# Kernel tuning notes

Measured on AMD Instinct MI355X. Metric: run time of the kernel, lower is better.

The kernel has to match this reference:

```python
"""Two-layer hybrid causal decoder trunk.

Layer 0 (even): RMSNorm -> one combined input projection whose columns are split
  between (A) a causal multi-scale pooling mixer (4 channel groups, trailing windows
  2/4/8/16, mean minus token, per-group linear map, per-channel scale) and (B) causal
  differential attention (4 heads, two softmax maps per head, learned lambda, partial
  rotary on the first quarter of each q/k head dim, per-head RMS sub-norm); the two
  head-group outputs are concatenated and mixed by one output projection; residual add.
Layer 1 (odd): RMSNorm -> (C) Conformer convolution module (pointwise+GLU, causal
  depthwise conv width 31, LayerNorm over channels, swish, pointwise); residual add.
Every layer: RMSNorm -> squared-ReLU MLP (hidden 4*D_MODEL); residual add.
Final RMSNorm.

Input  x: (BATCH, SEQ, D_MODEL) float32
Output  : (BATCH, SEQ, D_MODEL)
"""
import math
import jax, jax.numpy as jnp
from jax import lax

D_MODEL = 1024
BATCH = 4
SEQ = 8192
DEPTH = 2

N_EVEN = (DEPTH + 1) // 2
N_ODD = DEPTH // 2

POOL_WIDTH = D_MODEL // 2
POOL_WINDOWS = (2, 4, 8, 16)
N_POOL_GROUPS = len(POOL_WINDOWS)
POOL_GROUP = POOL_WIDTH // N_POOL_GROUPS

ATTN_WIDTH = D_MODEL - POOL_WIDTH
DA_HEAD_V = 128
DA_HEADS = ATTN_WIDTH // DA_HEAD_V
DA_HEAD_QK = DA_HEAD_V // 2
ROT_DIM = DA_HEAD_QK // 4
ROPE_THETA = 500000.0
Q_BLOCK = 128

IN_WIDTH = POOL_WIDTH + 3 * ATTN_WIDTH

CONV_WIDTH = D_MODEL
CONV_KERNEL = 31

D_FF = 4 * D_MODEL

RMS_EPS = 1e-6
LN_EPS = 1e-5
SUBLN_EPS = 1e-5


def rmsnorm(x, g, eps=RMS_EPS):
    xf = x.astype(jnp.float32)
    y = xf * lax.rsqrt(jnp.mean(xf * xf, axis=-1, keepdims=True) + eps)
    return (y * g.astype(jnp.float32)).astype(x.dtype)


def layernorm(x, g, b, eps=LN_EPS):
    xf = x.astype(jnp.float32)
    mu = jnp.mean(xf, axis=-1, keepdims=True)
    var = jnp.mean(jnp.square(xf - mu), axis=-1, keepdims=True)
    y = (xf - mu) * lax.rsqrt(var + eps)
    return (y * g.astype(jnp.float32) + b.astype(jnp.float32)).astype(x.dtype)


def rope_tables(S):
    pos = jnp.arange(S, dtype=jnp.float32)
    inv_freq = ROPE_THETA ** (-jnp.arange(0, ROT_DIM, 2, dtype=jnp.float32) / ROT_DIM)
    ang = pos[:, None] * inv_freq[None, :]
    return jnp.cos(ang), jnp.sin(ang)


def rope_partial(x, cos, sin):
    half = ROT_DIM // 2
    xr = x[..., :ROT_DIM].astype(jnp.float32)
    x1, x2 = xr[..., :half], xr[..., half:]
    c = cos[None, :, None, None, :]
    s = sin[None, :, None, None, :]
    rot = jnp.concatenate([x1 * c - x2 * s, x2 * c + x1 * s], axis=-1).astype(x.dtype)
    return jnp.concatenate([rot, x[..., ROT_DIM:]], axis=-1)


def multiscale_pool(u):
    B, S, _ = u.shape
    uf = u.astype(jnp.float32).reshape(B, S, N_POOL_GROUPS, POOL_GROUP)
    cs = jnp.cumsum(uf, axis=1)
    t = jnp.arange(S)
    outs = []
    for g, w in enumerate(POOL_WINDOWS):
        c = cs[:, :, g]
        prev = jnp.pad(c, ((0, 0), (w, 0), (0, 0)))[:, :S]
        cnt = jnp.minimum(t + 1, w).astype(jnp.float32)[None, :, None]
        outs.append((c - prev) / cnt - uf[:, :, g])
    return jnp.stack(outs, axis=2).astype(u.dtype)


def diff_attention(q, k, v, lam):
    B, S = q.shape[:2]
    nb = S // Q_BLOCK
    scale = DA_HEAD_QK ** -0.5
    qb = q.reshape(B, nb, Q_BLOCK, DA_HEADS, 2, DA_HEAD_QK).transpose(1, 0, 2, 3, 4, 5)
    k_pos = jnp.arange(S)

    def one_block(args):
        i, qi = args
        s = jnp.einsum('bqhcd,bkhcd->bhcqk', qi, k,
                       preferred_element_type=jnp.float32) * scale
        q_pos = i * Q_BLOCK + jnp.arange(Q_BLOCK)
        mask = k_pos[None, :] <= q_pos[:, None]
        s = jnp.where(mask, s, -jnp.inf)
        p = jax.nn.softmax(s, axis=-1)
        w = p[:, :, 0] - lam * p[:, :, 1]
        return jnp.einsum('bhqk,bkhe->bqhe', w.astype(v.dtype), v)

    out = lax.map(one_block, (jnp.arange(nb), qb))
    return out.transpose(1, 0, 2, 3, 4).reshape(B, S, DA_HEADS, DA_HEAD_V)


def pool_diff_mixer(h, layer_idx, cos, sin, w_in, pool_w, pool_scale,
                    lam_q1, lam_k1, lam_q2, lam_k2, subln, w_out):
    B, S, _ = h.shape
    z = h @ w_in
    u = z[..., :POOL_WIDTH]
    q = z[..., POOL_WIDTH:POOL_WIDTH + ATTN_WIDTH].reshape(B, S, DA_HEADS, 2, DA_HEAD_QK)
    k = z[..., POOL_WIDTH + ATTN_WIDTH:POOL_WIDTH + 2 * ATTN_WIDTH].reshape(
        B, S, DA_HEADS, 2, DA_HEAD_QK)
    v = z[..., POOL_WIDTH + 2 * ATTN_WIDTH:].reshape(B, S, DA_HEADS, DA_HEAD_V)

    pooled = multiscale_pool(u)
    a_out = jnp.einsum('bsgc,gcd->bsgd', pooled, pool_w).reshape(B, S, POOL_WIDTH)
    a_out = a_out * pool_scale

    q = rope_partial(q, cos, sin)
    k = rope_partial(k, cos, sin)
    lambda_init = 0.8 - 0.6 * math.exp(-0.3 * layer_idx)
    lam = (jnp.exp(jnp.sum(lam_q1.astype(jnp.float32) * lam_k1.astype(jnp.float32)))
           - jnp.exp(jnp.sum(lam_q2.astype(jnp.float32) * lam_k2.astype(jnp.float32)))
           + lambda_init)
    o = diff_attention(q, k, v, lam)
    o = rmsnorm(o, subln, SUBLN_EPS) * (1.0 - lambda_init)
    b_out = o.reshape(B, S, ATTN_WIDTH)

    return jnp.concatenate([a_out, b_out.astype(a_out.dtype)], axis=-1) @ w_out


def conformer_conv(h, pw1_w, pw1_b, dw_w, dw_b, ln_g, ln_b, pw2_w, pw2_b):
    a = h @ pw1_w + pw1_b
    g = a[..., :CONV_WIDTH] * jax.nn.sigmoid(a[..., CONV_WIDTH:])
    y = lax.conv_general_dilated(
        g, dw_w[:, None, :].astype(g.dtype), window_strides=(1,),
        padding=((CONV_KERNEL - 1, 0),),
        dimension_numbers=('NWC', 'WIO', 'NWC'),
        feature_group_count=CONV_WIDTH) + dw_b
    y = jax.nn.silu(layernorm(y, ln_g, ln_b))
    return y @ pw2_w + pw2_b


def sq_relu_mlp(h, w_up, w_down):
    return jnp.square(jax.nn.relu(h @ w_up)) @ w_down


def setup_inputs(seed: int = 0) -> dict:
    key = jax.random.key(seed)
    ks = iter(jax.random.split(key, 32))

    def nrm(shape, scale):
        return jax.random.normal(next(ks), shape, jnp.float32) * scale

    def gain(shape):
        return 1.0 + nrm(shape, 0.05)

    return {
        "x": nrm((BATCH, SEQ, D_MODEL), 1.0),
        "mix_norm": gain((DEPTH, D_MODEL)),
        "mlp_norm": gain((DEPTH, D_MODEL)),
        "w_up": nrm((DEPTH, D_MODEL, D_FF), D_MODEL ** -0.5),
        "w_down": nrm((DEPTH, D_FF, D_MODEL), D_FF ** -0.5),
        "final_norm": gain((D_MODEL,)),
        "w_in": nrm((N_EVEN, D_MODEL, IN_WIDTH), D_MODEL ** -0.5),
        "pool_w": nrm((N_EVEN, N_POOL_GROUPS, POOL_GROUP, POOL_GROUP), POOL_GROUP ** -0.5),
        "pool_scale": gain((N_EVEN, POOL_WIDTH)),
        "lam_q1": nrm((N_EVEN, DA_HEAD_QK), 0.1),
        "lam_k1": nrm((N_EVEN, DA_HEAD_QK), 0.1),
        "lam_q2": nrm((N_EVEN, DA_HEAD_QK), 0.1),
        "lam_k2": nrm((N_EVEN, DA_HEAD_QK), 0.1),
        "subln": gain((N_EVEN, DA_HEAD_V)),
        "w_out": nrm((N_EVEN, D_MODEL, D_MODEL), D_MODEL ** -0.5),
        "conv_pw1_w": nrm((N_ODD, D_MODEL, 2 * CONV_WIDTH), D_MODEL ** -0.5),
        "conv_pw1_b": nrm((N_ODD, 2 * CONV_WIDTH), 0.02),
        "conv_dw_w": nrm((N_ODD, CONV_KERNEL, CONV_WIDTH), CONV_KERNEL ** -0.5),
        "conv_dw_b": nrm((N_ODD, CONV_WIDTH), 0.02),
        "conv_ln_g": gain((N_ODD, CONV_WIDTH)),
        "conv_ln_b": nrm((N_ODD, CONV_WIDTH), 0.02),
        "conv_pw2_w": nrm((N_ODD, CONV_WIDTH, D_MODEL), CONV_WIDTH ** -0.5),
        "conv_pw2_b": nrm((N_ODD, D_MODEL), 0.02),
    }


def reference(x, mix_norm, mlp_norm, w_up, w_down, final_norm,
              w_in, pool_w, pool_scale, lam_q1, lam_k1, lam_q2, lam_k2, subln, w_out,
              conv_pw1_w, conv_pw1_b, conv_dw_w, conv_dw_b, conv_ln_g, conv_ln_b,
              conv_pw2_w, conv_pw2_b):
    S = x.shape[1]
    cos, sin = rope_tables(S)
    h = x
    for l in range(DEPTH):
        j = l // 2
        hn = rmsnorm(h, mix_norm[l])
        if l % 2 == 0:
            mix = pool_diff_mixer(hn, l, cos, sin, w_in[j], pool_w[j], pool_scale[j],
                                  lam_q1[j], lam_k1[j], lam_q2[j], lam_k2[j],
                                  subln[j], w_out[j])
        else:
            mix = conformer_conv(hn, conv_pw1_w[j], conv_pw1_b[j], conv_dw_w[j],
                                 conv_dw_b[j], conv_ln_g[j], conv_ln_b[j],
                                 conv_pw2_w[j], conv_pw2_b[j])
        h = h + mix.astype(h.dtype)
        h = h + sq_relu_mlp(rmsnorm(h, mlp_norm[l]), w_up[l], w_down[l]).astype(h.dtype)
    return rmsnorm(h, final_norm)
```

## Files before the change

kernel.hip:

```cpp
#include <hip/hip_runtime.h>
#include <hip/hip_cooperative_groups.h>
#include <cstdio>
#include <cstdint>
#include <cmath>
namespace cg = cooperative_groups;

__device__ __forceinline__ int opaque_tid() { int t = threadIdx.x; asm volatile("" : "+v"(t)); return t; }

namespace pg8 {
#define PG8_LAS __attribute__((address_space(3)))
typedef unsigned short bf16_t;
typedef short bf16x8 __attribute__((ext_vector_type(8)));
typedef float f32x4 __attribute__((ext_vector_type(4)));
typedef unsigned u32x4 __attribute__((ext_vector_type(4)));
constexpr int BM = 256, BK = 64, HALF = 128, HTB = HALF * BK * 2  , STAGE_BYTES = 8 * HTB, NXCD = 8, WGM = 8;

__host__ __device__ __forceinline__ int lds_byte(int r, int c) { const int st = (r >> 4) * 2 + (c >> 5), rr = r & 15, cc = c & 31, ob = rr * 64 + cc * 2; return st * 1024 + (ob ^ (((ob >> 9) & 1) << 5)); }
__host__ __device__ __forceinline__ void stage_rc(int b, int& R, int& C) { const int st = b / 1024, sb = b % 1024, swz = sb ^ (((sb >> 9) & 1) << 5); R = (st >> 1) * 16 + swz / 64; C = (st & 1) * 32 + (swz % 64) / 2; }
__host__ __device__ __forceinline__ int perm32(int rho) { const int n = rho >> 4, i = rho & 15; return 8 * (i >> 2) + 4 * n + (i & 3); }

struct Unit { int pm, pn; };
struct Gemm { const bf16_t* A; const bf16_t* Bt; int M, N, K; };

struct StaticOrder {
// ... 49 lines not shown
#pragma unroll
                        for (int e = 0; e < 4; ++e) { p0[e] = __shfl_xor(v0[e], 16); p1[e] = __shfl_xor(v1[e], 16); }
                        if (fq == 0) { v0 = v0 * c0 - p0 * s0; v1 = v1 * c1 - p1 * s1; }
                        else if (fq == 1) { v0 = v0 * c0 + p0 * s0; v1 = v1 * c1 + p1 * s1; }
                    }
                    v0 = v0 * sc; v1 = v1 * sc;
                    *(u32x4*)(base + (size_t)row * 512 + cs0 + bj * HALF) = pack8(v0, v1);
                }
            }
    }
};

struct EpiRes {
    static constexpr bool PERM = true, AFTER_DRAIN = false;
    const float* R; float* H; bf16_t* HB; const float* bias; float* ssp;
    __device__ __forceinline__ void operator()(const f32x4 (&acc)[2][2][4][2], const Unit& u, int wr, int wc, int fr, int fq) const {
        const int row0 = u.pm * BM + wr * 64 + fr, col0 = u.pn * BM + wc * 32 + 8 * fq;
        f32x4 bv[2][2];
#pragma unroll
        for (int bj = 0; bj < 2; ++bj)
#pragma unroll
            for (int n = 0; n < 2; ++n) bv[bj][n] = bias ? *(const f32x4*)(bias + col0 + bj * HALF + 4 * n) : (f32x4){0.f, 0.f, 0.f, 0.f};
#pragma unroll
        for (int ai = 0; ai < 2; ++ai)
#pragma unroll
            for (int m = 0; m < 4; ++m) {
                const int row = row0 + ai * HALF + m * 16; float ss = 0.f;
#pragma unroll
                for (int bj = 0; bj < 2; ++bj) {
                    const size_t off = (size_t)row * 1024 + col0 + bj * HALF;
                    const f32x4 r0 = *(const f32x4*)(R + off), r1 = *(const f32x4*)(R + off + 4);
                    const f32x4 v0 = acc[ai][bj][m][0] + bv[bj][0] + r0, v1 = acc[ai][bj][m][1] + bv[bj][1] + r1;
                    *(f32x4*)(H + off) = v0; *(f32x4*)(H + off + 4) = v1;
                    *(u32x4*)(HB + off) = pack8(v0, v1);
                    ss += (v0[0] * v0[0] + v0[1] * v0[1]) + (v0[2] * v0[2] + v0[3] * v0[3]) + (v1[0] * v1[0] + v1[1] * v1[1]) + (v1[2] * v1[2] + v1[3] * v1[3]);
                }
                ss += __shfl_xor(ss, 16); ss += __shfl_xor(ss, 32);
                if (fq == 0) ssp[(size_t)row * 16 + u.pn * 4 + wc] = ss;
                asm volatile("" ::: "memory");
            }
    }
};

struct EpiUp {
    static constexpr bool PERM = true, AFTER_DRAIN = false;
    bf16_t* O; const float* ssp;
    __device__ __forceinline__ void operator()(const f32x4 (&acc)[2][2][4][2], const Unit& u, int wr, int wc, int fr, int fq) const {
        const int row0 = u.pm * BM + wr * 64 + fr, col0 = u.pn * BM + wc * 32 + 8 * fq;
#pragma unroll
        for (int ai = 0; ai < 2; ++ai)
#pragma unroll
            for (int m = 0; m < 4; ++m) {
                const int row = row0 + ai * HALF + m * 16; const float s = row_inv_rms(ssp, row);
#pragma unroll
                for (int bj = 0; bj < 2; ++bj) {
                    f32x4 v0 = acc[ai][bj][m][0] * s, v1 = acc[ai][bj][m][1] * s;
#pragma unroll
                    for (int e = 0; e < 4; ++e) { const float a = fmaxf(v0[e], 0.f), b = fmaxf(v1[e], 0.f); v0[e] = a * a; v1[e] = b * b; }
                    *(u32x4*)(O + (size_t)row * 4096 + col0 + bj * HALF) = pack8(v0, v1);
                }
                asm volatile("" ::: "memory");
            }
    }
};

struct EpiGlu {
    static constexpr bool PERM = true, AFTER_DRAIN = false;
// ... 166 lines not shown
constexpr size_t WS_AB = 48 * MiB;
constexpr size_t WS_BIG = 112 * MiB;
constexpr size_t WS_Z = WS_BIG, WS_CAT = WS_BIG + 128 * MiB, WS_HID = WS_BIG, WS_G = WS_BIG, WS_Y = WS_BIG + 64 * MiB;
constexpr size_t WS_END = WS_BIG + 256 * MiB;

__device__ __forceinline__ unsigned pk2(float lo, float hi) { return pg8::cvt_pk_bf16(lo, hi); }
__device__ __forceinline__ float bflo(unsigned v) { return __uint_as_float(v << 16); }
__device__ __forceinline__ float bfhi(unsigned v) { return __uint_as_float(v & 0xffff0000u); }
__device__ __forceinline__ float wave_sum(float v) {
#pragma unroll
    for (int o = 1; o < 64; o <<= 1) v += __shfl_xor(v, o);
    return v;
}

__device__ __forceinline__ void tr_item(const float* W, int ldw, int k0, int n0, const float* gain, bf16* WT, int ldt, int drow0, LAS float* scr, int lane) {
#pragma unroll 8
    for (int i = 0; i < 32; ++i) { const int kk = 2 * i + (lane >> 5); const float g = gain ? gain[k0 + kk] : 1.0f; scr[kk * 33 + (lane & 31)] = W[(size_t)(k0 + kk) * ldw + n0 + (lane & 31)] * g; }
    LDS_WAIT();
    const int c = lane & 7;
#pragma unroll
    for (int j = 0; j < 4; ++j) { const int n = (lane >> 3) + 8 * j; const LAS float* s = scr + (8 * c) * 33 + n;
        u32x4 o; o.x = pk2(s[0 * 33], s[1 * 33]); o.y = pk2(s[2 * 33], s[3 * 33]); o.z = pk2(s[4 * 33], s[5 * 33]); o.w = pk2(s[6 * 33], s[7 * 33]);
        *(u32x4*)(WT + (size_t)(drow0 + n) * ldt + k0 + 8 * c) = o; }
    LDS_WAIT();
}
__device__ __forceinline__ void tr_matrix_item(const float* W, int K, int N, int kbase, const float* gain, bf16* WT, int ldt, int item, bool glu, LAS float* scr, int lane) {
    const int nblk = N / 32, kb = item / nblk, nb = item % nblk; const int k0 = kbase + 64 * kb, n0 = 32 * nb;
    int drow0 = n0;
    if (glu) { const int half = n0 >= 1024 ? 1 : 0, j = n0 - half * 1024; drow0 = 256 * (j >> 7) + 128 * half + (j & 127); }
    tr_item(W, N, k0, n0, gain, WT, ldt, drow0, scr, lane);
}

struct Args {
    const float* in[23]; float* out; unsigned char* ws; float invf[8];
};

__device__ __forceinline__ void prologue(const Args& a, LAS unsigned char* lds, int vcu, int G, int wave, int lane) {
    unsigned char* ws = a.ws;
    LAS float* scr = (LAS float*)(lds + wave * 16384);
    const int gw = vcu * NWAVES + wave, NGW = G * NWAVES;
    const float* x = a.in[0]; const float* mix_norm = a.in[1]; const float* mlp_norm = a.in[2]; const float* w_up = a.in[3]; const float* w_down = a.in[4];
    const float* w_in = a.in[6]; const float* pool_w = a.in[7]; const float* pool_scale = a.in[8]; const float* w_out = a.in[14];
    const float* pw1 = a.in[15]; const float* pw2 = a.in[21];
    bf16* WIN = (bf16*)(ws + WS_WIN); bf16* WCAT = (bf16*)(ws + WS_WCAT); bf16* WUP = (bf16*)(ws + WS_WUP); bf16* WDN = (bf16*)(ws + WS_WDN);
    bf16* PW1 = (bf16*)(ws + WS_PW1); bf16* PW2 = (bf16*)(ws + WS_PW2);
    constexpr int I_IN = 16 * 64, I_OUT = 8 * 32, I_UP = 16 * 128, I_DN = 64 * 32, I_PW1 = 16 * 64, I_PW2 = 16 * 32;
    constexpr int NITEMS = I_IN + I_OUT + 2 * I_UP + 2 * I_DN + I_PW1 + I_PW2;
    for (int it = gw; it < NITEMS; it += NGW) {
        int r = it;
        if (r < I_IN) { tr_matrix_item(w_in, 1024, 2048, 0, nullptr, WIN, 1024, r, false, scr, lane); continue; } r -= I_IN;
        if (r < I_OUT) { tr_matrix_item(w_out, 512, 1024, 512, nullptr, WCAT, 1024, r, false, scr, lane); continue; } r -= I_OUT;
        if (r < I_UP) { tr_matrix_item(w_up, 1024, 4096, 0, mlp_norm, WUP, 1024, r, false, scr, lane); continue; } r -= I_UP;
        if (r < I_UP) { tr_matrix_item(w_up + (size_t)1024 * 4096, 1024, 4096, 0, mlp_norm + 1024, WUP + (size_t)4096 * 1024, 1024, r, false, scr, lane); continue; } r -= I_UP;
        if (r < I_DN) { tr_matrix_item(w_down, 4096, 1024, 0, nullptr, WDN, 4096, r, false, scr, lane); continue; } r -= I_DN;
        if (r < I_DN) { tr_matrix_item(w_down + (size_t)4096 * 1024, 4096, 1024, 0, nullptr, WDN + (size_t)1024 * 4096, 4096, r, false, scr, lane); continue; } r -= I_DN;
        if (r < I_PW1) { tr_matrix_item(pw1, 1024, 2048, 0, mix_norm + 1024, PW1, 1024, r, true, scr, lane); continue; } r -= I_PW1;
        tr_matrix_item(pw2, 1024, 1024, 0, nullptr, PW2, 1024, r, false, scr, lane);
    }
    for (int it = gw; it < 16 * 64; it += NGW) {
        const int nb = it & 15, kb = it >> 4; const int n = nb * 64 + lane, k0 = kb * 8, g = k0 >> 7;
        float acc8[8];
#pragma unroll
        for (int i = 0; i < 8; ++i) acc8[i] = 0.f;
        for (int d = 0; d < 128; ++d) {
            const float wv = w_out[(size_t)(g * 128 + d) * 1024 + n] * pool_scale[g * 128 + d];
#pragma unroll
            for (int i = 0; i < 8; ++i) acc8[i] += pool_w[(size_t)(k0 + i) * 128 + d] * wv;
// ... 5 lines not shown
        float* rope = (float*)(ws + WS_ROPE);
        const int gt = (vcu * NWAVES + wave) * 64 + lane, NGT = NGW * 64;
        for (int idx = gt; idx < 8192 * 8; idx += NGT) {
            const int pos = idx >> 3, i = idx & 7;
            const float angf = (float)pos * a.invf[i];
            const double ang = (double)angf;
            const double n = __builtin_rint(ang * 0.15915494309189535);
            const double y = ang - n * 6.283185307179586476925;
            const double y2 = y * y;
            double sp = 1.0, cp = 1.0;
#pragma unroll
            for (int k = 13; k >= 1; --k) { sp = 1.0 - sp * y2 / (double)((2 * k) * (2 * k + 1)); cp = 1.0 - cp * y2 / (double)((2 * k - 1) * (2 * k)); }
            rope[idx] = (float)cp; rope[65536 + idx] = (float)(y * sp);
        }
    }
    {
        bf16* XN = (bf16*)(ws + WS_AB);
        f32x4 gv[4];
#pragma unroll
        for (int j = 0; j < 4; ++j) gv[j] = ((const f32x4*)mix_norm)[lane + 64 * j];
        for (int m = gw; m < M; m += NGW) {
            const f32x4* xr = (const f32x4*)(x + (size_t)m * DM) + lane;
            f32x4 v[4]; float s = 0.f;
#pragma unroll
            for (int j = 0; j < 4; ++j) { v[j] = xr[64 * j]; s += (v[j][0] * v[j][0] + v[j][1] * v[j][1]) + (v[j][2] * v[j][2] + v[j][3] * v[j][3]); }
            const float inv = 1.0f / sqrtf(wave_sum(s) * (1.0f / DM) + 1e-6f);
            u32x2* o8 = (u32x2*)(XN + (size_t)m * DM) + lane;
#pragma unroll
            for (int j = 0; j < 4; ++j) { u32x2 o; o.x = pk2(v[j][0] * inv * gv[j][0], v[j][1] * inv * gv[j][1]); o.y = pk2(v[j][2] * inv * gv[j][2], v[j][3] * inv * gv[j][3]); o8[64 * j] = o; }
        }
    }
}

__device__ __forceinline__ void pool_phase(const bf16* U, bf16* CAT, int vcu, int G, int tid) {
    const int gt = vcu * (NWAVES * 64) + tid, NGT = G * NWAVES * 64;
    for (int it = gt; it < M * 64; it += NGT) {
        const int row = it >> 6, c8 = it & 63; const int t = row & (SEQ - 1); const int g = c8 >> 4; const int w = 2 << g;
        const int cnt = (t + 1 < w) ? (t + 1) : w;
        float s[8];
#pragma unroll
        for (int e = 0; e < 8; ++e) s[e] = 0.f;
        float tok[8];
        for (int j = 0; j < cnt; ++j) {
            const u32x4 v = *(const u32x4*)(U + (size_t)(row - j) * 512 + c8 * 8);
            const float f[8] = {bflo(v.x), bfhi(v.x), bflo(v.y), bfhi(v.y), bflo(v.z), bfhi(v.z), bflo(v.w), bfhi(v.w)};
#pragma unroll
            for (int e = 0; e < 8; ++e) { s[e] += f[e]; if (j == 0) tok[e] = f[e]; }
        }
        const float ic = 1.0f / (float)cnt;
        u32x4 o; o.x = pk2(s[0] * ic - tok[0], s[1] * ic - tok[1]); o.y = pk2(s[2] * ic - tok[2], s[3] * ic - tok[3]);
        o.z = pk2(s[4] * ic - tok[4], s[5] * ic - tok[5]); o.w = pk2(s[6] * ic - tok[6], s[7] * ic - tok[7]);
        *(u32x4*)(CAT + (size_t)row * 1024 + c8 * 8) = o;
    }
}

namespace att {
constexpr int KBUF = 0, VBUF = 49152, XOFF = 0, WSF = 98304, SLOT = 16384;
__device__ __forceinline__ int crow(int r, int hi) { return (r & 3) + 8 * (r >> 2) + 4 * hi; }
__device__ __forceinline__ void glds16(const void* gsrc, unsigned lds_dst) { unsigned keep;
    asm volatile("s_mov_b32 %0, m0\n\ts_mov_b32 m0, %2\n\ts_nop 0\n\tglobal_load_lds_dwordx4 %1, off\n\ts_mov_b32 m0, %0" : "=&s"(keep) : "v"(gsrc), "s"(lds_dst) : "memory"); }
typedef short v4i16_t __attribute__((ext_vector_type(4)));
__device__ __forceinline__ s16x4 vtr(LAS const unsigned char* p) { return __builtin_bit_cast(s16x4, __builtin_amdgcn_ds_read_tr16_b64_v4i16((LAS v4i16_t*)p)); }
#define MX3(a, b, c) __builtin_fmaxf(__builtin_fmaxf((a), (b)), (c))
#define MFMA32(a, b, c) __builtin_amdgcn_mfma_f32_32x32x16_bf16(a, b, c, 0, 0, 0)
#define SBAR() __builtin_amdgcn_sched_barrier(0)
#define PIN(x) asm volatile("" : "+v"(x))
constexpr float THR = 8.0f;

__device__ __forceinline__ bf16x8 vfrag(LAS const unsigned char* vp, int i) {
    const int off = (i & 3) * 4096 + (i >> 2) * 1024;
    const s16x4 lo = vtr(vp + off), hh = vtr(vp + off + 512);
    return (bf16x8){lo[0], lo[1], lo[2], lo[3], hh[0], hh[1], hh[2], hh[3]};
}
__device__ __forceinline__ bf16x8 kfrag(LAS const unsigned char* kp, int j) {
    return *(LAS const bf16x8*)(kp + (j >> 1) * 2048 + (j & 1) * 512);
}
#define SEL32(A, B, e) ((e) < 16 ? A[(e) & 15] : B[(e) & 15])

template <bool DO_PV, bool DO_QK, bool BAND>
__device__ __forceinline__ void step(f32x16& S0, f32x16& S1, f32x16& T0, f32x16& T1, f32x16 (&o)[4], u32x4 (&pw)[4], const bf16x8 (&qr)[4],
                                     float& mref, float& l, float& alpha, bool& resc, LAS const unsigned char* kp, LAS const unsigned char* vp, int jb, int qrel, int hi) {
    bf16x8 vf[16]; bf16x8 kf[8];
    if (DO_PV) { vf[0] = vfrag(vp, 0); vf[1] = vfrag(vp, 1); }
    if (BAND) {
        const int kb = 64 * jb + 4 * hi;
#pragma unroll
        for (int r = 0; r < 16; ++r) { const int kv = kb + (r & 3) + 8 * (r >> 2); if (kv > qrel) S0[r] = -INFINITY; if (kv + 32 > qrel) S1[r] = -INFINITY; }
    }
    SBAR();
    float ma = 0.f, mb = 0.f, rm = 0.f;
#pragma unroll
    for (int i = 0; i < 16; ++i) {
        if (DO_PV) { if (i + 2 < 16) vf[i + 2] = vfrag(vp, i + 2); o[i & 3] = MFMA32(__builtin_bit_cast(bf16x8, pw[i >> 2]), vf[i], o[i & 3]); }
        if (i == 0) { ma = MX3(S0[0], S0[1], S1[0]); mb = MX3(S0[2], S0[3], S1[1]); ma = MX3(ma, S1[2], S1[3]);
                      ma = MX3(ma, S0[4], S0[5]); mb = MX3(mb, S0[6], S0[7]); PIN(ma); PIN(mb); }
        else if (i == 1) { ma = MX3(ma, S1[4], S1[5]); mb = MX3(mb, S1[6], S1[7]); ma = MX3(ma, S0[8], S0[9]); mb = MX3(mb, S0[10], S0[11]); ma = MX3(ma, S1[8], S1[9]); PIN(ma); PIN(mb); }
        else if (i == 2) { mb = MX3(mb, S1[10], S1[11]); ma = MX3(ma, S0[12], S0[13]); mb = MX3(mb, S0[14], S0[15]); ma = MX3(ma, S1[12], S1[13]); mb = MX3(mb, S1[14], S1[15]);
                           rm = __builtin_fmaxf(ma, mb); PIN(rm); }
        else if (i == 3) {
            auto rr = __builtin_amdgcn_permlane32_swap(__float_as_uint(rm), __float_as_uint(rm), false, false);
            rm = __builtin_fmaxf(__uint_as_float(rr[0]), __uint_as_float(rr[1]));
            const bool grow = rm > mref + THR; const float mnew = grow ? rm : mref;
            alpha = __builtin_amdgcn_exp2f(mref - mnew); l *= alpha; mref = mnew; resc = __any(grow);
            PIN(mref); PIN(l);
        }
        if (i >= 3) {
            const int e0 = ((i - 3) * 32) / 13, e1 = ((i - 2) * 32) / 13;
#pragma unroll
            for (int e = e0; e < e1; ++e) { if (e < 16) S0[e] = __builtin_amdgcn_exp2f(S0[e] - mref); else S1[e - 16] = __builtin_amdgcn_exp2f(S1[e - 16] - mref); }
            PIN(S0); PIN(S1);
        }
        SBAR();
    }
    if (DO_QK) { kf[0] = kfrag(kp, 0); kf[1] = kfrag(kp, 1); T0 = f32x16{}; T1 = f32x16{}; }
    float sacc = 0.f;
#pragma unroll
    for (int j = 0; j < 8; ++j) {
        if (DO_QK) { if (j + 2 < 8) kf[j + 2] = kfrag(kp, j + 2); if (j & 1) T1 = MFMA32(kf[j], qr[j >> 1], T1); else T0 = MFMA32(kf[j], qr[j >> 1], T0); }
        const int e = 4 * j;
        const float x0 = SEL32(S0, S1, e), x1 = SEL32(S0, S1, e + 1), x2 = SEL32(S0, S1, e + 2), x3 = SEL32(S0, S1, e + 3);
        sacc += x0; sacc += x1; sacc += x2; sacc += x3; PIN(sacc);
        const unsigned w0 = pk2(x0, x1), w1 = pk2(x2, x3);
        if (j & 1) { pw[j >> 1].z = w0; pw[j >> 1].w = w1; } else { pw[j >> 1].x = w0; pw[j >> 1].y = w1; }
        PIN(pw[j >> 1]);
        SBAR();
    }
    l += sacc;
}

__device__ __forceinline__ void attn_unit(int b, int h, int qb, const bf16* Q, const bf16* K, const bf16* V, bf16* CAT, const float* subln, float lam, LAS unsigned char* lds) {
    const int tid = opaque_tid(), lane = tid & 63, r32 = lane & 31, hi = lane >> 5; const int wid = __builtin_amdgcn_readfirstlane(tid >> 6);
    const int comp = wid >> 2, wq = wid & 3;
    const size_t rowbase = (size_t)b * SEQ; const int q0 = qb * 128; const int NT = (q0 + 128) / 64;
    const unsigned lds0 = (unsigned)(size_t)lds;
    LAS float* wsf = (LAS float*)(lds + WSF) + wid * 64;
    const bf16* Qw = Q + (rowbase + q0 + wq * 32 + r32) * 512 + h * 128 + comp * 64;
    bf16x8 qr[4];
#pragma unroll
    for (int d0 = 0; d0 < 4; ++d0) qr[d0] = *(const bf16x8*)(Qw + d0 * 16 + hi * 8);
    const bf16* ksrc[2]; const bf16* vsrc[2]; unsigned kdst[2], vdst[2];
#pragma unroll
    for (int i = 0; i < 2; ++i) { const int p = 2 * wid + i; const int kc = p >> 3, ch = p & 7, db = p >> 2, rg = p & 3;
        ksrc[i] = K + (rowbase + lane) * 512 + h * 128 + kc * 64 + ch * 8; kdst[i] = lds0 + KBUF + kc * 8192 + ch * 1024;
        vsrc[i] = V + (rowbase + 16 * rg + (lane >> 2)) * 512 + h * 128 + db * 32 + (lane & 3) * 8; vdst[i] = lds0 + VBUF + db * 4096 + rg * 1024; }
#define DMA_K(t) do { const unsigned so_ = (unsigned)(((t) % 3) * SLOT); _Pragma("unroll") for (int i_ = 0; i_ < 2; ++i_) glds16(ksrc[i_] + (size_t)(t) * 64 * 512, (unsigned)__builtin_amdgcn_readfirstlane(kdst[i_] + so_)); } while (0)
#define DMA_V(t) do { const unsigned so_ = (unsigned)(((t) % 3) * SLOT); _Pragma("unroll") for (int i_ = 0; i_ < 2; ++i_) glds16(vsrc[i_] + (size_t)(t) * 64 * 512, (unsigned)__builtin_amdgcn_readfirstlane(vdst[i_] + so_)); } while (0)
    f32x16 o[4];
#pragma unroll
    for (int d0 = 0; d0 < 4; ++d0) o[d0] = f32x16{};
    float mref = -INFINITY, l = 0.f, alpha = 1.f; bool resc = false;
    const int qrel = wq * 32 + r32;
    u32x4 pw[4];
#pragma unroll
    for (int k = 0; k < 4; ++k) pw[k] = (u32x4){0u, 0u, 0u, 0u};
    LAS const unsigned char* kbase = lds + KBUF + comp * 8192 + hi * 1024 + r32 * 16;
    LAS const unsigned char* vbase = lds + VBUF + ((lane >> 4) & 1) * 32 + (lane & 3) * 8 + (4 * hi + ((lane & 15) >> 2)) * 64;
    asm volatile("s_waitcnt vmcnt(0)" ::: "memory");
    DMA_K(0); DMA_V(0); DMA_K(1); if (2 < NT) DMA_K(2);
    if (2 < NT) asm volatile("s_waitcnt vmcnt(6)" ::: "memory"); else asm volatile("s_waitcnt vmcnt(4)" ::: "memory");
    __builtin_amdgcn_s_barrier(); asm volatile("" ::: "memory");
    f32x16 SA = f32x16{}, SB = f32x16{}, TA, TB;
#pragma unroll
    for (int j = 0; j < 8; ++j) { const bf16x8 kf = kfrag(kbase, j); if (j & 1) SB = MFMA32(kf, qr[j >> 1], SB); else SA = MFMA32(kf, qr[j >> 1], SA); }
    if (2 < NT) asm volatile("s_waitcnt vmcnt(2) lgkmcnt(0)" ::: "memory"); else asm volatile("s_waitcnt vmcnt(0) lgkmcnt(0)" ::: "memory");
    __builtin_amdgcn_s_barrier(); asm volatile("" ::: "memory");
#define ITER(DP, DQ, BD, S0_, S1_, T0_, T1_, t_, jb_) do { const int tt_ = (t_); \
        int nfl_ = 0; if (tt_ + 3 < NT) { DMA_K(tt_ + 3); nfl_ += 2; } if (tt_ + 1 < NT) { DMA_V(tt_ + 1); nfl_ += 2; } \
        int ko_ = ((tt_ + 1) % 3) * SLOT, vo_ = ((tt_ + 2) % 3) * SLOT; asm volatile("" : "+s"(ko_), "+s"(vo_));     \
        step<DP, DQ, BD>(S0_, S1_, T0_, T1_, o, pw, qr, mref, l, alpha, resc, kbase + ko_, vbase + vo_, (jb_), qrel, hi); \
        if (nfl_ == 4) asm volatile("s_waitcnt vmcnt(4) lgkmcnt(0)" ::: "memory"); else if (nfl_ == 2) asm volatile("s_waitcnt vmcnt(2) lgkmcnt(0)" ::: "memory"); else asm volatile("s_waitcnt vmcnt(0) lgkmcnt(0)" ::: "memory"); \
        __builtin_amdgcn_s_barrier(); asm volatile("" ::: "memory"); \
        if (resc) { if (hi == 0) wsf[r32] = alpha; LDS_WAIT(); \
            _Pragma("unroll") for (int r = 0; r < 16; ++r) { const float f_ = wsf[crow(r, hi)]; _Pragma("unroll") for (int d0 = 0; d0 < 4; ++d0) o[d0][r] *= f_; } } \
    } while (0)
    if (NT == 2) {
        ITER(false, true, true, SA, SB, TA, TB, 0, 0);
        ITER(true, false, true, TA, TB, SA, SB, 1, 1);
    } else {
        ITER(false, true, false, SA, SB, TA, TB, 0, 0);
        ITER(true, true, false, TA, TB, SA, SB, 1, 0);
        for (int t = 2; t < NT - 2; t += 2) {
            ITER(true, true, false, SA, SB, TA, TB, t, 0);
            ITER(true, true, false, TA, TB, SA, SB, t + 1, 0);
        }
        ITER(true, true, true, SA, SB, TA, TB, NT - 2, 0);
        ITER(true, false, true, TA, TB, SA, SB, NT - 1, 1);
    }
#undef ITER
    {
        int vo_ = ((NT - 1) % 3) * SLOT; asm volatile("" : "+s"(vo_));
        LAS const unsigned char* vp = vbase + vo_;
#pragma unroll
        for (int i = 0; i < 16; ++i) o[i & 3] = MFMA32(__builtin_bit_cast(bf16x8, pw[i >> 2]), vfrag(vp, i), o[i & 3]);
    }
    LDS_WAIT();
    __builtin_amdgcn_s_barrier(); asm volatile("" ::: "memory");
#undef DMA_K
#undef DMA_V
    const int tid2 = opaque_tid(), lane2 = tid2 & 63, r32b = lane2 & 31, hib = lane2 >> 5;
    LAS float* wsf2 = (LAS float*)(lds + WSF) + __builtin_amdgcn_readfirstlane(tid2 >> 6) * 64;
    { auto rr = __builtin_amdgcn_permlane32_swap(__float_as_uint(l), __float_as_uint(l), false, false); l = __uint_as_float(rr[0]) + __uint_as_float(rr[1]); }
    if (hib == 0) wsf2[r32b] = 1.0f / l;
    LDS_WAIT();
    float rli[16];
#pragma unroll
    for (int r = 0; r < 16; ++r) rli[r] = wsf2[crow(r, hib)];
    LAS float* X = (LAS float*)(lds + XOFF);
    if (comp == 1) {
#pragma unroll
        for (int d0 = 0; d0 < 4; ++d0)
#pragma unroll
            for (int r = 0; r < 16; ++r) X[((wq * 4 + d0) * 16 + r) * 64 + lane2] = lam * o[d0][r] * rli[r];
    }
    LDS_WAIT();
    __builtin_amdgcn_s_barrier(); asm volatile("" ::: "memory");
    if (comp == 0) {
        float ssq[16];
#pragma unroll
        for (int r = 0; r < 16; ++r) ssq[r] = 0.f;
#pragma unroll
        for (int d0 = 0; d0 < 4; ++d0)
#pragma unroll
            for (int r = 0; r < 16; ++r) { const float v = o[d0][r] * rli[r] - X[((wq * 4 + d0) * 16 + r) * 64 + lane2]; o[d0][r] = v; ssq[r] += v * v; }
#pragma unroll
        for (int r = 0; r < 16; ++r) {
            float s = ssq[r];
            s += __shfl_xor(s, 1); s += __shfl_xor(s, 2); s += __shfl_xor(s, 4); s += __shfl_xor(s, 8); s += __shfl_xor(s, 16);
            ssq[r] = 0.8f / sqrtf(s * (1.0f / 128.0f) + 1e-5f);
// ... 158 lines not shown
            else XB_SPIN(xb_ld(&bar[XB_TOPGEN]) == tg, bar);
            __builtin_amdgcn_fence(__ATOMIC_ACQUIRE, "agent");
            xb_add(&bar[XB_XGEN(b.x)], 1u);
            asm volatile("s_waitcnt vmcnt(0)" ::: "memory");
        } else {
            XB_SPIN(xb_ld(&bar[XB_XGEN(b.x)]) == gen, bar);
            __builtin_amdgcn_fence(__ATOMIC_ACQUIRE, "agent");
            asm volatile("s_waitcnt vmcnt(0)" ::: "memory");
        }
    }
    __syncthreads();
}

#ifndef PHASE_MASK
#define PHASE_MASK 0xfff
#endif
#define PH(k) ((PHASE_MASK >> (k)) & 1)
#ifndef PROBE_REPEAT
#define PROBE_REPEAT -1
#endif
#define REP(k) for (int rep_ = 0; rep_ < ((k) == PROBE_REPEAT ? 2 : 1); ++rep_)
__global__ void __launch_bounds__(NWAVES * 64, 2) fwd_megakernel(Args args) {
    extern __shared__ __attribute__((aligned(16))) unsigned char lds_raw[];
    LAS unsigned char* lds = (LAS unsigned char*)lds_raw;
    cg::grid_group grid = cg::this_grid();
    const int tid = threadIdx.x, lane = tid & 63; const int wave = __builtin_amdgcn_readfirstlane(tid >> 6);
    const int G = gridDim.x; const int bx = blockIdx.x; const int vcu = (G % 8 == 0) ? (bx % 8) * (G / 8) + bx / 8 : bx;
    unsigned char* ws = args.ws;
#define WSP(T, off) ((T*)(ws + (off)))
    float* H = args.out;
    unsigned* barw = (unsigned*)(ws + WS_CTL);
    volatile LAS unsigned* bst = (volatile LAS unsigned*)(lds + MISC_OFF);
    if (threadIdx.x < 2) bst[threadIdx.x] = 0u;
    if (blockIdx.x == 0) for (int i = threadIdx.x; i < XCD_BAR_WORDS; i += NWAVES * 64) __hip_atomic_store(barw + i, 0u, __ATOMIC_RELAXED, __HIP_MEMORY_SCOPE_AGENT);
    REP(0) if (PH(0)) { const int t_ = opaque_tid(); prologue(args, lds, vcu, G, __builtin_amdgcn_readfirstlane(t_ >> 6), t_ & 63); }
    grid.sync();
    const XcdBarrier xbar = xcd_barrier_post(barw, bst);
    REP(1) if (PH(1)) { pg8::Gemm g{WSP(bf16, WS_AB), WSP(bf16, WS_WIN), M, INW, DM}; pg8::StaticOrder S; S.init(M, INW, G, bx); pg8::EpiIn E{WSP(bf16, WS_Z), WSP(float, WS_ROPE)};
      pg8::gemm_phase<pg8::EpiIn, pg8::StaticOrder, true, true>(lds, g, S, E); }
    xcd_barrier(xbar);
    REP(2) if (PH(2)) {
        bf16* Z = WSP(bf16, WS_Z); bf16* CAT = WSP(bf16, WS_CAT);
        pool_phase(Z, CAT, vcu, G, opaque_tid());
        float sa = args.in[9][lane] * args.in[10][lane], sb = args.in[11][lane] * args.in[12][lane];
        sa = wave_sum(sa); sb = wave_sum(sb);
        const float lam = __builtin_amdgcn_exp2f(sa * 1.4426950408889634f) - __builtin_amdgcn_exp2f(sb * 1.4426950408889634f) + 0.2f;
        const bf16* Qp = Z + (size_t)M * 512; const bf16* Kp = Z + (size_t)2 * M * 512; const bf16* Vp = Z + (size_t)3 * M * 512;
        for (int u = vcu; u < 16 * 16; u += G) {
            const int bh = u >> 4, s = u & 15;
#pragma unroll 1
            for (int i = 0; i < 4; ++i) { const int qb = (i == 0) ? s : (i == 1) ? 31 - s : (i == 2) ? 32 + s : 63 - s;
                att::attn_unit(bh >> 2, bh & 3, qb, Qp, Kp, Vp, CAT, args.in[13], lam, lds); }
        }
    }
    xcd_barrier(xbar);
    REP(3) if (PH(3)) { pg8::Gemm g{WSP(bf16, WS_CAT), WSP(bf16, WS_WCAT), M, DM, DM}; pg8::StaticOrder S; S.init(M, DM, G, bx); pg8::EpiRes E{args.in[0], H, WSP(bf16, WS_AB), nullptr, WSP(float, WS_SSP)};
      pg8::gemm_phase<pg8::EpiRes, pg8::StaticOrder, true, true>(lds, g, S, E); }
    xcd_barrier(xbar);
    REP(4) if (PH(4)) { pg8::Gemm g{WSP(bf16, WS_AB), WSP(bf16, WS_WUP), M, DFF, DM}; pg8::StaticOrder S; S.init(M, DFF, G, bx); pg8::EpiUp E{WSP(bf16, WS_HID), WSP(float, WS_SSP)};
      pg8::gemm_phase<pg8::EpiUp, pg8::StaticOrder, true, true>(lds, g, S, E); }
    xcd_barrier(xbar);
    REP(5) if (PH(5)) { pg8::Gemm g{WSP(bf16, WS_HID), WSP(bf16, WS_WDN), M, DM, DFF}; pg8::StaticOrder S; S.init(M, DM, G, bx); pg8::EpiRes E{H, H, WSP(bf16, WS_AB), nullptr, WSP(float, WS_SSP)};
      pg8::gemm_phase<pg8::EpiRes, pg8::StaticOrder, true, true>(lds, g, S, E); }
    xcd_barrier(xbar);
    REP(6) if (PH(6)) { pg8::Gemm g{WSP(bf16, WS_AB), WSP(bf16, WS_PW1), M, INW, DM}; pg8::StaticOrder S; S.init(M, INW, G, bx); pg8::EpiGlu E{WSP(bf16, WS_G), WSP(float, WS_SSP), args.in[16]};
      pg8::gemm_phase<pg8::EpiGlu, pg8::StaticOrder, true, true>(lds, g, S, E); }
    xcd_barrier(xbar);
    REP(7) if (PH(7)) conv_phase(lds, WSP(bf16, WS_G), WSP(bf16, WS_Y), args.in[17], args.in[18], args.in[19], args.in[20], vcu, G);
    xcd_barrier(xbar);
    REP(8) if (PH(8)) { pg8::Gemm g{WSP(bf16, WS_Y), WSP(bf16, WS_PW2), M, DM, DM}; pg8::StaticOrder S; S.init(M, DM, G, bx); pg8::EpiRes E{H, H, WSP(bf16, WS_AB), args.in[22], WSP(float, WS_SSP)};
      pg8::gemm_phase<pg8::EpiRes, pg8::StaticOrder, true, true>(lds, g, S, E); }
    xcd_barrier(xbar);
    REP(9) if (PH(9)) { pg8::Gemm g{WSP(bf16, WS_AB), WSP(bf16, WS_WUP) + (size_t)DFF * DM, M, DFF, DM}; pg8::StaticOrder S; S.init(M, DFF, G, bx); pg8::EpiUp E{WSP(bf16, WS_HID), WSP(float, WS_SSP)};
      pg8::gemm_phase<pg8::EpiUp, pg8::StaticOrder, true, true>(lds, g, S, E); }
    xcd_barrier(xbar);
    REP(10) if (PH(10)) { pg8::Gemm g{WSP(bf16, WS_HID), WSP(bf16, WS_WDN) + (size_t)DM * DFF, M, DM, DFF}; pg8::StaticOrder S; S.init(M, DM, G, bx); pg8::EpiRes E{H, H, WSP(bf16, WS_AB), nullptr, WSP(float, WS_SSP)};
      pg8::gemm_phase<pg8::EpiRes, pg8::StaticOrder, true, true>(lds, g, S, E); }
    xcd_barrier(xbar);
    if (PH(11)) { const int t_ = opaque_tid(); final_phase(H, WSP(float, WS_SSP), args.in[5], vcu, G, __builtin_amdgcn_readfirstlane(t_ >> 6), t_ & 63); }
}

extern "C" void kernel_launch(void* const* d_in, const int* in_sizes, int n_in, void* d_out, int out_size, void* d_ws, size_t ws_size, hipStream_t stream) {
    static int grid = 0;
    if (grid == 0) {
        if (n_in != 23 || in_sizes[0] != M * DM || out_size != M * DM || ws_size < WS_END) { fprintf(stderr, "kernel_launch: unexpected shapes (n_in %d, in0 %d, out %d, ws %zu)\n", n_in, n_in > 0 ? in_sizes[0] : -1, out_size, ws_size); grid = -1; return; }
        int dev = 0, cus = 0, per_cu = 0;
        if (hipGetDevice(&dev) != hipSuccess || hipDeviceGetAttribute(&cus, hipDeviceAttributeMultiprocessorCount, dev) != hipSuccess) { grid = -1; return; }
        if (hipFuncSetAttribute((const void*)fwd_megakernel, hipFuncAttributeMaxDynamicSharedMemorySize, LDS_BYTES) != hipSuccess) { fprintf(stderr, "kernel_launch: hipFuncSetAttribute failed\n"); grid = -1; return; }
        if (hipOccupancyMaxActiveBlocksPerMultiprocessor(&per_cu, (const void*)fwd_megakernel, NWAVES * 64, LDS_BYTES) != hipSuccess || per_cu < 1) { fprintf(stderr, "kernel_launch: occupancy query says %d\n", per_cu); per_cu = 1; }
        (void)hipGetLastError();
        grid = cus * 1;
        fprintf(stderr, "kernel_launch: grid %d (cus %d, occupancy %d)\n", grid, cus, per_cu);
    }
    if (grid < 0) return;
    Args a{};
    for (int i = 0; i < 23; ++i) a.in[i] = (const float*)d_in[i];
    a.out = (float*)d_out; a.ws = (unsigned char*)d_ws;
    for (int i = 0; i < 8; ++i) a.invf[i] = (float)std::pow(500000.0, -(double)i / 8.0);
    void* kargs[] = {&a};
    hipError_t e = hipLaunchCooperativeKernel((const void*)fwd_megakernel, dim3(grid), dim3(NWAVES * 64), kargs, LDS_BYTES, stream);
    if (e != hipSuccess) fprintf(stderr, "kernel_launch: cooperative launch failed: %s (grid %d)\n", hipGetErrorString(e), grid);
}
```

Measured before the change: 2.250 ms.

## Replace grid.sync with XCD barrier, specialize pooling windows, reschedule attention DMA

Several unrelated changes. The barrier control words are now zeroed by a host memset before launch, and the cooperative grid.sync after the prologue becomes the cheaper XCD barrier; grid.sync is kept only behind a flag that defaults to zero. The pooling phase is templated per window size so the loads are unrolled, and the attention K/V prefetches are issued inside the step's MFMA sequence with uniform waitcnts. The final down-projection epilogue also skips the bf16 copy that nothing reads. The memset adds a separate launch, and the clamped redundant prefetches add some extra loads.

New measurement: 2.236 ms. Within noise of the previous version (-0.6%).

```diff
diff --git a/kernel.hip b/kernel.hip
--- a/kernel.hip
+++ b/kernel.hip
@@ -105,7 +105,7 @@
                     const f32x4 r0 = *(const f32x4*)(R + off), r1 = *(const f32x4*)(R + off + 4);
                     const f32x4 v0 = acc[ai][bj][m][0] + bv[bj][0] + r0, v1 = acc[ai][bj][m][1] + bv[bj][1] + r1;
                     *(f32x4*)(H + off) = v0; *(f32x4*)(H + off + 4) = v1;
-                    *(u32x4*)(HB + off) = pack8(v0, v1);
+                    if (HB) *(u32x4*)(HB + off) = pack8(v0, v1);
                     ss += (v0[0] * v0[0] + v0[1] * v0[1]) + (v0[2] * v0[2] + v0[3] * v0[3]) + (v1[0] * v1[0] + v1[1] * v1[1]) + (v1[2] * v1[2] + v1[3] * v1[3]);
                 }
                 ss += __shfl_xor(ss, 16); ss += __shfl_xor(ss, 32);
@@ -338,7 +338,7 @@
 }
 
 struct Args {
-    const float* in[23]; float* out; unsigned char* ws; float invf[8];
+    const float* in[23]; float* out; unsigned char* ws; float invf[8]; int use_cg; int pad;
 };
 
 __device__ __forceinline__ void prologue(const Args& a, LAS unsigned char* lds, int vcu, int G, int wave, int lane) {
@@ -410,25 +410,26 @@
     }
 }
 
+template <int W> __device__ __forceinline__ void pool_item(const bf16* U, bf16* CAT, int row, int c8) {
+    const int t = row & (SEQ - 1);
+    u32x4 v[W];
+#pragma unroll
+    for (int j = 0; j < W; ++j) { const int rj = (j <= t) ? row - j : row; v[j] = *(const u32x4*)(U + (size_t)rj * 512 + c8 * 8); }
+    float s[8];
+#pragma unroll
+    for (int e = 0; e < 8; ++e) s[e] = 0.f;
+#pragma unroll
+    for (int j = 0; j < W; ++j) { if (j <= t) { s[0] += bflo(v[j].x); s[1] += bfhi(v[j].x); s[2] += bflo(v[j].y); s[3] += bfhi(v[j].y); s[4] += bflo(v[j].z); s[5] += bfhi(v[j].z); s[6] += bflo(v[j].w); s[7] += bfhi(v[j].w); } }
+    const float ic = 1.0f / (float)((t + 1 < W) ? (t + 1) : W);
+    u32x4 o; o.x = pk2(s[0] * ic - bflo(v[0].x), s[1] * ic - bfhi(v[0].x)); o.y = pk2(s[2] * ic - bflo(v[0].y), s[3] * ic - bfhi(v[0].y));
+    o.z = pk2(s[4] * ic - bflo(v[0].z), s[5] * ic - bfhi(v[0].z)); o.w = pk2(s[6] * ic - bflo(v[0].w), s[7] * ic - bfhi(v[0].w));
+    *(u32x4*)(CAT + (size_t)row * 1024 + c8 * 8) = o;
+}
 __device__ __forceinline__ void pool_phase(const bf16* U, bf16* CAT, int vcu, int G, int tid) {
     const int gt = vcu * (NWAVES * 64) + tid, NGT = G * NWAVES * 64;
     for (int it = gt; it < M * 64; it += NGT) {
-        const int row = it >> 6, c8 = it & 63; const int t = row & (SEQ - 1); const int g = c8 >> 4; const int w = 2 << g;
-        const int cnt = (t + 1 < w) ? (t + 1) : w;
-        float s[8];
-#pragma unroll
-        for (int e = 0; e < 8; ++e) s[e] = 0.f;
-        float tok[8];
-        for (int j = 0; j < cnt; ++j) {
-            const u32x4 v = *(const u32x4*)(U + (size_t)(row - j) * 512 + c8 * 8);
-            const float f[8] = {bflo(v.x), bfhi(v.x), bflo(v.y), bfhi(v.y), bflo(v.z), bfhi(v.z), bflo(v.w), bfhi(v.w)};
-#pragma unroll
-            for (int e = 0; e < 8; ++e) { s[e] += f[e]; if (j == 0) tok[e] = f[e]; }
-        }
-        const float ic = 1.0f / (float)cnt;
-        u32x4 o; o.x = pk2(s[0] * ic - tok[0], s[1] * ic - tok[1]); o.y = pk2(s[2] * ic - tok[2], s[3] * ic - tok[3]);
-        o.z = pk2(s[4] * ic - tok[4], s[5] * ic - tok[5]); o.w = pk2(s[6] * ic - tok[6], s[7] * ic - tok[7]);
-        *(u32x4*)(CAT + (size_t)row * 1024 + c8 * 8) = o;
+        const int row = it >> 6, c8 = it & 63; const int g = c8 >> 4;
+        if (g == 0) pool_item<2>(U, CAT, row, c8); else if (g == 1) pool_item<4>(U, CAT, row, c8); else if (g == 2) pool_item<8>(U, CAT, row, c8); else pool_item<16>(U, CAT, row, c8);
     }
 }
 
@@ -457,7 +458,8 @@
 
 template <bool DO_PV, bool DO_QK, bool BAND>
 __device__ __forceinline__ void step(f32x16& S0, f32x16& S1, f32x16& T0, f32x16& T1, f32x16 (&o)[4], u32x4 (&pw)[4], const bf16x8 (&qr)[4],
-                                     float& mref, float& l, float& alpha, bool& resc, LAS const unsigned char* kp, LAS const unsigned char* vp, int jb, int qrel, int hi) {
+                                     float& mref, float& l, float& alpha, bool& resc, LAS const unsigned char* kp, LAS const unsigned char* vp, int jb, int qrel, int hi,
+                                     const bf16* ks0, const bf16* ks1, const bf16* vs0, const bf16* vs1, unsigned kd0, unsigned kd1, unsigned vd0, unsigned vd1) {
     bf16x8 vf[16]; bf16x8 kf[8];
     if (DO_PV) { vf[0] = vfrag(vp, 0); vf[1] = vfrag(vp, 1); }
     if (BAND) {
@@ -482,6 +484,7 @@
             alpha = __builtin_amdgcn_exp2f(mref - mnew); l *= alpha; mref = mnew; resc = __any(grow);
             PIN(mref); PIN(l);
         }
+        if (i == 4) glds16(ks0, kd0); else if (i == 7) glds16(ks1, kd1); else if (i == 10) glds16(vs0, vd0); else if (i == 13) glds16(vs1, vd1);
         if (i >= 3) {
             const int e0 = ((i - 3) * 32) / 13, e1 = ((i - 2) * 32) / 13;
 #pragma unroll
@@ -534,19 +537,23 @@
     LAS const unsigned char* kbase = lds + KBUF + comp * 8192 + hi * 1024 + r32 * 16;
     LAS const unsigned char* vbase = lds + VBUF + ((lane >> 4) & 1) * 32 + (lane & 3) * 8 + (4 * hi + ((lane & 15) >> 2)) * 64;
     asm volatile("s_waitcnt vmcnt(0)" ::: "memory");
-    DMA_K(0); DMA_V(0); DMA_K(1); if (2 < NT) DMA_K(2);
-    if (2 < NT) asm volatile("s_waitcnt vmcnt(6)" ::: "memory"); else asm volatile("s_waitcnt vmcnt(4)" ::: "memory");
+    DMA_K(0); DMA_V(0); DMA_K(1);
+    { const int t2 = (2 < NT) ? 2 : NT - 1; _Pragma("unroll") for (int i_ = 0; i_ < 2; ++i_) glds16(ksrc[i_] + (size_t)t2 * 64 * 512, (unsigned)__builtin_amdgcn_readfirstlane(kdst[i_] + 2 * SLOT)); }
+    asm volatile("s_waitcnt vmcnt(6)" ::: "memory");
     __builtin_amdgcn_s_barrier(); asm volatile("" ::: "memory");
     f32x16 SA = f32x16{}, SB = f32x16{}, TA, TB;
 #pragma unroll
     for (int j = 0; j < 8; ++j) { const bf16x8 kf = kfrag(kbase, j); if (j & 1) SB = MFMA32(kf, qr[j >> 1], SB); else SA = MFMA32(kf, qr[j >> 1], SA); }
-    if (2 < NT) asm volatile("s_waitcnt vmcnt(2) lgkmcnt(0)" ::: "memory"); else asm volatile("s_waitcnt vmcnt(0) lgkmcnt(0)" ::: "memory");
+    asm volatile("s_waitcnt vmcnt(2) lgkmcnt(0)" ::: "memory");
     __builtin_amdgcn_s_barrier(); asm volatile("" ::: "memory");
 #define ITER(DP, DQ, BD, S0_, S1_, T0_, T1_, t_, jb_) do { const int tt_ = (t_); \
-        int nfl_ = 0; if (tt_ + 3 < NT) { DMA_K(tt_ + 3); nfl_ += 2; } if (tt_ + 1 < NT) { DMA_V(tt_ + 1); nfl_ += 2; } \
-        int ko_ = ((tt_ + 1) % 3) * SLOT, vo_ = ((tt_ + 2) % 3) * SLOT; asm volatile("" : "+s"(ko_), "+s"(vo_));     \
-        step<DP, DQ, BD>(S0_, S1_, T0_, T1_, o, pw, qr, mref, l, alpha, resc, kbase + ko_, vbase + vo_, (jb_), qrel, hi); \
-        if (nfl_ == 4) asm volatile("s_waitcnt vmcnt(4) lgkmcnt(0)" ::: "memory"); else if (nfl_ == 2) asm volatile("s_waitcnt vmcnt(2) lgkmcnt(0)" ::: "memory"); else asm volatile("s_waitcnt vmcnt(0) lgkmcnt(0)" ::: "memory"); \
+        const int tk_ = (tt_ + 3 < NT) ? tt_ + 3 : NT - 1, tv_ = (tt_ + 1 < NT) ? tt_ + 1 : NT - 1;        \
+        int ko_ = ((tt_ + 1) % 3) * SLOT, vo_ = ((tt_ + 2) % 3) * SLOT, kso_ = (tt_ % 3) * SLOT; asm volatile("" : "+s"(ko_), "+s"(vo_), "+s"(kso_));     \
+        step<DP, DQ, BD>(S0_, S1_, T0_, T1_, o, pw, qr, mref, l, alpha, resc, kbase + ko_, vbase + vo_, (jb_), qrel, hi, \
+            ksrc[0] + (size_t)tk_ * 64 * 512, ksrc[1] + (size_t)tk_ * 64 * 512, vsrc[0] + (size_t)tv_ * 64 * 512, vsrc[1] + (size_t)tv_ * 64 * 512, \
+            (unsigned)__builtin_amdgcn_readfirstlane(kdst[0] + kso_), (unsigned)__builtin_amdgcn_readfirstlane(kdst[1] + kso_), \
+            (unsigned)__builtin_amdgcn_readfirstlane(vdst[0] + ko_), (unsigned)__builtin_amdgcn_readfirstlane(vdst[1] + ko_)); \
+        asm volatile("s_waitcnt vmcnt(4) lgkmcnt(0)" ::: "memory"); \
         __builtin_amdgcn_s_barrier(); asm volatile("" ::: "memory"); \
         if (resc) { if (hi == 0) wsf[r32] = alpha; LDS_WAIT(); \
             _Pragma("unroll") for (int r = 0; r < 16; ++r) { const float f_ = wsf[crow(r, hi)]; _Pragma("unroll") for (int d0 = 0; d0 < 4; ++d0) o[d0][r] *= f_; } } \
@@ -571,7 +578,7 @@
 #pragma unroll
         for (int i = 0; i < 16; ++i) o[i & 3] = MFMA32(__builtin_bit_cast(bf16x8, pw[i >> 2]), vfrag(vp, i), o[i & 3]);
     }
-    LDS_WAIT();
+    asm volatile("s_waitcnt vmcnt(0) lgkmcnt(0)" ::: "memory");
     __builtin_amdgcn_s_barrier(); asm volatile("" ::: "memory");
 #undef DMA_K
 #undef DMA_V
@@ -796,10 +803,11 @@
     unsigned* barw = (unsigned*)(ws + WS_CTL);
     volatile LAS unsigned* bst = (volatile LAS unsigned*)(lds + MISC_OFF);
     if (threadIdx.x < 2) bst[threadIdx.x] = 0u;
-    if (blockIdx.x == 0) for (int i = threadIdx.x; i < XCD_BAR_WORDS; i += NWAVES * 64) __hip_atomic_store(barw + i, 0u, __ATOMIC_RELAXED, __HIP_MEMORY_SCOPE_AGENT);
+    __syncthreads();
+    if (args.use_cg) grid.sync();
+    const XcdBarrier xbar = xcd_barrier_post(barw, bst);
     REP(0) if (PH(0)) { const int t_ = opaque_tid(); prologue(args, lds, vcu, G, __builtin_amdgcn_readfirstlane(t_ >> 6), t_ & 63); }
-    grid.sync();
-    const XcdBarrier xbar = xcd_barrier_post(barw, bst);
+    xcd_barrier(xbar);
     REP(1) if (PH(1)) { pg8::Gemm g{WSP(bf16, WS_AB), WSP(bf16, WS_WIN), M, INW, DM}; pg8::StaticOrder S; S.init(M, INW, G, bx); pg8::EpiIn E{WSP(bf16, WS_Z), WSP(float, WS_ROPE)};
       pg8::gemm_phase<pg8::EpiIn, pg8::StaticOrder, true, true>(lds, g, S, E); }
     xcd_barrier(xbar);
@@ -838,7 +846,7 @@
     REP(9) if (PH(9)) { pg8::Gemm g{WSP(bf16, WS_AB), WSP(bf16, WS_WUP) + (size_t)DFF * DM, M, DFF, DM}; pg8::StaticOrder S; S.init(M, DFF, G, bx); pg8::EpiUp E{WSP(bf16, WS_HID), WSP(float, WS_SSP)};
       pg8::gemm_phase<pg8::EpiUp, pg8::StaticOrder, true, true>(lds, g, S, E); }
     xcd_barrier(xbar);
-    REP(10) if (PH(10)) { pg8::Gemm g{WSP(bf16, WS_HID), WSP(bf16, WS_WDN) + (size_t)DM * DFF, M, DM, DFF}; pg8::StaticOrder S; S.init(M, DM, G, bx); pg8::EpiRes E{H, H, WSP(bf16, WS_AB), nullptr, WSP(float, WS_SSP)};
+    REP(10) if (PH(10)) { pg8::Gemm g{WSP(bf16, WS_HID), WSP(bf16, WS_WDN) + (size_t)DM * DFF, M, DM, DFF}; pg8::StaticOrder S; S.init(M, DM, G, bx); pg8::EpiRes E{H, H, nullptr, nullptr, WSP(float, WS_SSP)};
       pg8::gemm_phase<pg8::EpiRes, pg8::StaticOrder, true, true>(lds, g, S, E); }
     xcd_barrier(xbar);
     if (PH(11)) { const int t_ = opaque_tid(); final_phase(H, WSP(float, WS_SSP), args.in[5], vcu, G, __builtin_amdgcn_readfirstlane(t_ >> 6), t_ & 63); }
@@ -857,6 +865,7 @@
         fprintf(stderr, "kernel_launch: grid %d (cus %d, occupancy %d)\n", grid, cus, per_cu);
     }
     if (grid < 0) return;
+    if (hipMemsetAsync((char*)d_ws + WS_CTL, 0, 16384, stream) != hipSuccess) { fprintf(stderr, "kernel_launch: hipMemsetAsync failed\n"); return; }
     Args a{};
     for (int i = 0; i < 23; ++i) a.in[i] = (const float*)d_in[i];
     a.out = (float*)d_out; a.ws = (unsigned char*)d_ws;
```
